# Kernel optimization log

Hardware: AMD Instinct MI355X
Metric: run time of the kernel (lower is better)

The kernel has to match this reference:

```python
import math
import jax, jax.numpy as jnp
from jax import lax

D_MODEL = 2048
BATCH = 2
SEQ = 16384
DEPTH = 4
DEC_BATCH = 8
DEC_SEQ = 4096

GDN_HEADS = 8
GDN_DK = 128
GDN_DV = 128
GDN_CONV = 3
GDN_CHUNK = 64
GDN_WIDTH = GDN_HEADS * GDN_DV
GDN_CONV_CH = 2 * GDN_HEADS * GDN_DK + GDN_HEADS * GDN_DV
SWA_HEADS = 8
SWA_KV_HEADS = 2
SWA_DH = 128
SWA_WINDOW = 128
SWA_BLOCK = 128
SWA_WIDTH = SWA_HEADS * SWA_DH
DIFF_HEADS = 8
DIFF_DH = 64
DIFF_DV = 2 * DIFF_DH
DIFF_WIDTH = DIFF_HEADS * DIFF_DV
DIFF_QBLOCK = 128
N_BRANCH = 3
BRANCH_WIDTH = GDN_WIDTH
NORM_EPS = 1e-6

IN_SIZES = (
    GDN_CONV_CH,
    GDN_WIDTH,
    2 * GDN_HEADS,
    2 * GDN_HEADS,
    SWA_HEADS * SWA_DH,
    2 * SWA_KV_HEADS * SWA_DH,
    SWA_WIDTH,
    2 * DIFF_HEADS * DIFF_DH,
    2 * DIFF_HEADS * DIFF_DH,
    DIFF_WIDTH,
    DIFF_WIDTH,
    N_BRANCH * D_MODEL,
)
IN_WIDTH = sum(IN_SIZES)


def rms_norm(x, gain):
    xf = x.astype(jnp.float32)
    y = xf * lax.rsqrt(jnp.mean(xf * xf, axis=-1, keepdims=True) + NORM_EPS)
    return (y * gain.astype(jnp.float32)).astype(x.dtype)


def l2_normalize(x):
    return x * lax.rsqrt(jnp.sum(x * x, axis=-1, keepdims=True) + NORM_EPS)


def alibi_slopes(n_heads):
    return jnp.asarray([2.0 ** (-8.0 * (h + 1) / n_heads) for h in range(n_heads)], jnp.float32)


def split_columns(a, sizes):
    idx, acc = [], 0
    for s in sizes[:-1]:
        acc += s
        idx.append(acc)
    return jnp.split(a, idx, axis=-1)


def centred_depthwise_conv(x, w):
    k = w.shape[0]
    pad = k // 2
    t = x.shape[1]
    xp = jnp.pad(x, ((0, 0), (pad, pad), (0, 0)))
    return sum(xp[:, j:j + t] * w[j] for j in range(k))


def gated_delta_chunked(q, k, v, g, beta):
    b, t, h, dk = q.shape
    dv = v.shape[-1]
    c = GDN_CHUNK
    n = t // c

    def chunks(a):
        return jnp.moveaxis(a.reshape((b, n, c, h) + a.shape[3:]), 3, 1)

    q, k, v, g, beta = chunks(q), chunks(k), chunks(v), chunks(g), chunks(beta)
    gc = jnp.cumsum(g, axis=-1)
    idx = jnp.arange(c)
    incl = idx[:, None] >= idx[None, :]
    strict = idx[:, None] > idx[None, :]
    decay = jnp.exp(jnp.where(incl, gc[..., :, None] - gc[..., None, :], -jnp.inf))
    kb = k * beta[..., None]
    low = jnp.einsum('bhncd,bhnsd->bhncs', kb, k) * decay * strict
    m = low + jnp.eye(c, dtype=jnp.float32)
    rhs = jnp.concatenate([v * beta[..., None], kb * jnp.exp(gc)[..., None]], axis=-1)
    sol = lax.linalg.triangular_solve(m, rhs, left_side=True, lower=True, unit_diagonal=True)
    u, w = sol[..., :dv], sol[..., dv:]
    qk = jnp.einsum('bhncd,bhnsd->bhncs', q, k) * decay
    q_dec = q * jnp.exp(gc)[..., None]
    g_last = gc[..., -1]
    k_dec = k * jnp.exp(g_last[..., None] - gc)[..., None]

    def step(s, xs):
        q_n, w_n, u_n, qk_n, k_n, gl_n = xs
        v_new = u_n - jnp.einsum('bhcd,bhde->bhce', w_n, s)
        o = jnp.einsum('bhcd,bhde->bhce', q_n, s) + jnp.einsum('bhcs,bhse->bhce', qk_n, v_new)
        s = s * jnp.exp(gl_n)[..., None, None] + jnp.einsum('bhcd,bhce->bhde', k_n, v_new)
        return s, o

    xs = tuple(jnp.moveaxis(a, 2, 0) for a in (q_dec, w, u, qk, k_dec, g_last))
    s0 = jnp.zeros((b, h, dk, dv), jnp.float32)
    _, o = lax.scan(step, s0, xs)
    o = jnp.moveaxis(o, 0, 2)
    return jnp.moveaxis(o, 1, 3).reshape(b, t, h, dv)


def gdn_mixer(qkv, z, beta_raw, a_raw, conv_w, a_log, dt_bias, norm_gain):
    b, t, _ = qkv.shape
    f32 = jnp.float32
    qkv = jax.nn.silu(centred_depthwise_conv(qkv, conv_w)).astype(f32)
    q, k, v = jnp.split(qkv, [GDN_HEADS * GDN_DK, 2 * GDN_HEADS * GDN_DK], axis=-1)
    q = l2_normalize(q.reshape(b, t, GDN_HEADS, GDN_DK)) * (GDN_DK ** -0.5)
    k = l2_normalize(k.reshape(b, t, GDN_HEADS, GDN_DK))
    v = v.reshape(b, t, GDN_HEADS, GDN_DV)
    beta = jax.nn.sigmoid(beta_raw.astype(f32)).reshape(b, t, 2, GDN_HEADS)
    g = -jnp.exp(a_log.astype(f32)) * jax.nn.softplus(a_raw.astype(f32).reshape(b, t, 2, GDN_HEADS) + dt_bias.astype(f32))
    o_fwd = gated_delta_chunked(q, k, v, g[:, :, 0], beta[:, :, 0])
    flip = lambda a: jnp.flip(a, axis=1)
    o_bwd = flip(gated_delta_chunked(flip(q), flip(k), flip(v), flip(g[:, :, 1]), flip(beta[:, :, 1])))
    o = rms_norm(o_fwd + o_bwd, norm_gain).astype(z.dtype)
    return o.reshape(b, t, GDN_WIDTH) * jax.nn.silu(z)


def swa_mixer(q, kv, z, q_gain, k_gain, sink):
    b, t, _ = q.shape
    h, kvh, dh, blk = SWA_HEADS, SWA_KV_HEADS, SWA_DH, SWA_BLOCK
    grp = h // kvh
    nb = t // blk
    q = rms_norm(q.reshape(b, t, h, dh), q_gain)
    k, v = jnp.split(kv, 2, axis=-1)
    k = rms_norm(k.reshape(b, t, kvh, dh), k_gain)
    v = v.reshape(b, t, kvh, dh)

    def neighbourhood(a):
        ap = jnp.pad(a, ((0, 0), (blk, blk), (0, 0), (0, 0)))
        parts = [ap[:, j * blk:j * blk + t].reshape(b, nb, blk, kvh, dh) for j in range(3)]
        return jnp.concatenate(parts, axis=2)

    kb, vb = neighbourhood(k), neighbourhood(v)
    qb = q.reshape(b, nb, blk, kvh, grp, dh)
    s = jnp.einsum('bnqkgd,bnskd->bnkgqs', qb, kb).astype(jnp.float32) * (dh ** -0.5)
    qi = jnp.arange(blk)
    si = jnp.arange(3 * blk)
    rel = si[None, :] - blk - qi[:, None]
    k_pos = jnp.arange(nb)[:, None] * blk - blk + si[None, :]
    valid = (jnp.abs(rel) <= SWA_WINDOW)[None] & ((k_pos >= 0) & (k_pos < t))[:, None, :]
    slopes = alibi_slopes(h).reshape(kvh, grp)
    s = s - slopes[:, :, None, None] * jnp.abs(rel).astype(jnp.float32)
    s = jnp.where(valid[:, None, None], s, -jnp.inf)
    sink_l = sink.astype(jnp.float32).reshape(kvh, grp)[:, :, None, None]
    mx = jnp.maximum(jnp.max(s, axis=-1, keepdims=True), sink_l)
    p = jnp.exp(s - mx)
    p = p / (jnp.sum(p, axis=-1, keepdims=True) + jnp.exp(sink_l - mx))
    o = jnp.einsum('bnkgqs,bnskd->bnqkgd', p.astype(v.dtype), vb)
    return o.reshape(b, t, SWA_WIDTH) * jax.nn.silu(z)


def diff_mixer(q, k, v, z, q_gain, k_gain, lam, norm_gain, lambda_init):
    b, t, _ = q.shape
    h, d, qbk = DIFF_HEADS, DIFF_DH, DIFF_QBLOCK
    nq = t // qbk
    q = rms_norm(q.reshape(b, t, h, 2, d), q_gain)
    k = rms_norm(k.reshape(b, t, h, 2, d), k_gain)
    v = v.reshape(b, t, h, DIFF_DV)
    lf = lam.astype(jnp.float32)
    lmbda = jnp.exp(jnp.sum(lf[0] * lf[1])) - jnp.exp(jnp.sum(lf[2] * lf[3])) + lambda_init
    slopes = alibi_slopes(h)
    k_pos = jnp.arange(t)
    qb = jnp.moveaxis(q.reshape(b, nq, qbk, h, 2, d), 1, 0)

    def block(args):
        q_blk, start = args
        s = jnp.einsum('bqhmd,bshmd->bhmqs', q_blk, k).astype(jnp.float32) * (d ** -0.5)
        q_pos = start + jnp.arange(qbk)
        dist = jnp.abs(q_pos[:, None] - k_pos[None, :]).astype(jnp.float32)
        s = s - slopes[:, None, None, None] * dist
        p = jax.nn.softmax(s, axis=-1)
        a = p[:, :, 0] - lmbda * p[:, :, 1]
        return jnp.einsum('bhqs,bshe->bqhe', a.astype(v.dtype), v)

    o = lax.map(block, (qb, jnp.arange(nq) * qbk))
    o = jnp.moveaxis(o, 0, 1).reshape(b, t, h, DIFF_DV)
    o = rms_norm(o, norm_gain) * (1.0 - lambda_init)
    return o.reshape(b, t, DIFF_WIDTH) * jax.nn.silu(z)


def encoder_layer(x, layer_idx, norm_gain, w_in, conv_w, gdn_a_log, gdn_dt_bias, gdn_norm_gain,
                  swa_q_gain, swa_k_gain, swa_sink, diff_q_gain, diff_k_gain, diff_lambda,
                  diff_norm_gain, w_branch, w_out):
    b, t, _ = x.shape
    hn = rms_norm(x, norm_gain)
    proj = hn @ w_in
    (g_qkv, g_z, g_beta, g_a, s_q, s_kv, s_z, d_q, d_k, d_v, d_z, merge) = split_columns(proj, IN_SIZES)
    y_a = gdn_mixer(g_qkv, g_z, g_beta, g_a, conv_w, gdn_a_log, gdn_dt_bias, gdn_norm_gain)
    y_b = swa_mixer(s_q, s_kv, s_z, swa_q_gain, swa_k_gain, swa_sink)
    lambda_init = 0.8 - 0.6 * math.exp(-0.3 * layer_idx)
    y_c = diff_mixer(d_q, d_k, d_v, d_z, diff_q_gain, diff_k_gain, diff_lambda, diff_norm_gain, lambda_init)
    branches = jnp.stack([y_a, y_b, y_c], axis=2)
    widened = jnp.einsum('btnc,ncd->btnd', branches, w_branch)
    gates = jax.nn.sigmoid(merge.reshape(b, t, N_BRANCH, D_MODEL))
    merged = jnp.sum(gates * widened, axis=2)
    return x + merged @ w_out


def run_trunk(x, norm_gain, w_in, conv_w, gdn_a_log, gdn_dt_bias, gdn_norm_gain, swa_q_gain,
              swa_k_gain, swa_sink, diff_q_gain, diff_k_gain, diff_lambda, diff_norm_gain, w_branch, w_out):
    for l in range(DEPTH):
        x = encoder_layer(x, l, norm_gain[l], w_in[l], conv_w[l], gdn_a_log[l], gdn_dt_bias[l],
                          gdn_norm_gain[l], swa_q_gain[l], swa_k_gain[l], swa_sink[l], diff_q_gain[l],
                          diff_k_gain[l], diff_lambda[l], diff_norm_gain[l], w_branch[l], w_out[l])
    return x


def setup_inputs(seed: int = 0) -> dict:
    key = jax.random.key(seed)
    ks = jax.random.split(key, 20)
    f32 = jnp.float32
    nrm = lambda k, shape: jax.random.normal(k, shape, f32)
    x_prompt = nrm(ks[0], (BATCH, SEQ, D_MODEL))
    x_sample = nrm(ks[1], (DEC_BATCH, DEC_SEQ, D_MODEL))
    norm_gain = 1.0 + 0.02 * nrm(ks[2], (DEPTH, D_MODEL))
    w_in = nrm(ks[3], (DEPTH, D_MODEL, IN_WIDTH)) * (D_MODEL ** -0.5)
    conv_w = nrm(ks[4], (DEPTH, GDN_CONV, GDN_CONV_CH)) * (GDN_CONV ** -0.5)
    gdn_a_log = jnp.log(jax.random.uniform(ks[5], (DEPTH, 2, GDN_HEADS), f32, 1.0, 16.0))
    dt = jnp.exp(jax.random.uniform(ks[6], (DEPTH, 2, GDN_HEADS), f32, math.log(1e-3), math.log(1e-1)))
    gdn_dt_bias = dt + jnp.log(-jnp.expm1(-dt))
    gdn_norm_gain = 1.0 + 0.02 * nrm(ks[7], (DEPTH, GDN_DV))
    swa_q_gain = 1.0 + 0.02 * nrm(ks[8], (DEPTH, SWA_DH))
    swa_k_gain = 1.0 + 0.02 * nrm(ks[9], (DEPTH, SWA_DH))
    swa_sink = 0.5 * nrm(ks[10], (DEPTH, SWA_HEADS))
    diff_q_gain = 1.0 + 0.02 * nrm(ks[11], (DEPTH, DIFF_DH))
    diff_k_gain = 1.0 + 0.02 * nrm(ks[12], (DEPTH, DIFF_DH))
    diff_lambda = 0.1 * nrm(ks[13], (DEPTH, 4, DIFF_DH))
    diff_norm_gain = 1.0 + 0.02 * nrm(ks[14], (DEPTH, DIFF_DV))
    w_branch = nrm(ks[15], (DEPTH, N_BRANCH, BRANCH_WIDTH, D_MODEL)) * (BRANCH_WIDTH ** -0.5)
    w_out = nrm(ks[16], (DEPTH, D_MODEL, D_MODEL)) * ((2.0 * DEPTH * D_MODEL) ** -0.5)
# ... rest of the reference not shown
```

## Files before the change

### kernel.hip

```cpp
#include <hip/hip_runtime.h>
#include <cstdio>
#include <cstdint>
namespace pg8 {
#define PG8_LAS __attribute__((address_space(3)))
typedef unsigned short bf16_t;
typedef short bf16x8 __attribute__((ext_vector_type(8)));
typedef float f32x4 __attribute__((ext_vector_type(4)));
typedef unsigned u32x4 __attribute__((ext_vector_type(4)));
constexpr int BM = 256, BK = 64, HALF = 128, HTB = HALF * BK * 2  , STAGE_BYTES = 8 * HTB, NXCD = 8, WGM = 8;

__host__ __device__ __forceinline__ int lds_byte(int r, int c) { const int st = (r >> 4) * 2 + (c >> 5), rr = r & 15, cc = c & 31, ob = rr * 64 + cc * 2; return st * 1024 + (ob ^ (((ob >> 9) & 1) << 5)); }
__host__ __device__ __forceinline__ void stage_rc(int b, int& R, int& C) { const int st = b / 1024, sb = b % 1024, swz = sb ^ (((sb >> 9) & 1) << 5); R = (st >> 1) * 16 + swz / 64; C = (st & 1) * 32 + (swz % 64) / 2; }
__host__ __device__ __forceinline__ int perm32(int rho) { const int n = rho >> 4, i = rho & 15; return 8 * (i >> 2) + 4 * n + (i & 3); }

struct Unit { int pm, pn; };
struct Gemm { const bf16_t* A; const bf16_t* Bt; int M, N, K; };

struct StaticOrder {
    int nM, nN, nwg, G, c;
    __host__ __device__ void init(int M, int N, int G_, int c_) { nM = M / BM; nN = N / BM; nwg = nM * nN; G = G_; c = c_; }
    __host__ __device__ bool next(int i, Unit& u) const {
        const long L = (long)i * G + c; if (L >= nwg) return false;
        int wgid = (int)L; { const int q = nwg / NXCD, r = nwg % NXCD, xcd = wgid % NXCD, off = wgid / NXCD; wgid = (xcd < r ? xcd * (q + 1) : r * (q + 1) + (xcd - r) * q) + off; }
        const int nig = WGM * nN, gid = wgid / nig, fm = gid * WGM, gsz = (nM - fm) < WGM ? (nM - fm) : WGM;
        u.pm = fm + ((wgid % nig) % gsz); u.pn = (wgid % nig) / gsz; return true;
    }
    __device__ __forceinline__ void a_ready(const Unit&) const {}
    __device__ __forceinline__ void done(const Unit&) const {}
};

typedef float f32x2_c __attribute__((ext_vector_type(2)));
typedef unsigned u32x2 __attribute__((ext_vector_type(2)));
// ... 26 lines not shown
struct EpiMerge {
    static constexpr bool PERM = true, AFTER_DRAIN = false;
    const bf16_t* G; int ldg; bf16_t* T; int ldt; bf16_t* O; int ldo;
    __device__ __forceinline__ void operator()(const f32x4 (&acc)[2][2][4][2], const Unit& u, int wr, int wc, int fr, int fq) const {
        const int n = u.pm >> 6, pm = u.pm & 63, pn = u.pn & 7;
        const int row0 = pm * BM + wr * 64 + fr, col0 = pn * BM + wc * 32 + 8 * fq;
        const bf16_t* Gn = G + n * 2048;
#pragma unroll
        for (int ai = 0; ai < 2; ++ai)
#pragma unroll
            for (int m2 = 0; m2 < 4; m2 += 2) {
                u32x4 gw[2][2], tw[2][2];
#pragma unroll
                for (int mm = 0; mm < 2; ++mm)
#pragma unroll
                    for (int bj = 0; bj < 2; ++bj) { const size_t row = (size_t)(row0 + ai * HALF + (m2 + mm) * 16); const int col = col0 + bj * HALF;
                        gw[mm][bj] = *(const u32x4*)(Gn + row * ldg + col); if (n >= 1) tw[mm][bj] = *(const u32x4*)(T + row * ldt + col); else tw[mm][bj] = (u32x4){0u, 0u, 0u, 0u}; }
#pragma unroll
                for (int mm = 0; mm < 2; ++mm)
#pragma unroll
                    for (int bj = 0; bj < 2; ++bj) { const int m = m2 + mm; const size_t row = (size_t)(row0 + ai * HALF + m * 16); const int col = col0 + bj * HALF;
                        const u32x4 g = gw[mm][bj], t = tw[mm][bj];
                        f32x4 v0 = acc[ai][bj][m][0], v1 = acc[ai][bj][m][1];
                        v0[0] = v0[0] * bflo(g.x) + bflo(t.x); v0[1] = v0[1] * bfhi(g.x) + bfhi(t.x); v0[2] = v0[2] * bflo(g.y) + bflo(t.y); v0[3] = v0[3] * bfhi(g.y) + bfhi(t.y);
                        v1[0] = v1[0] * bflo(g.z) + bflo(t.z); v1[1] = v1[1] * bfhi(g.z) + bfhi(t.z); v1[2] = v1[2] * bflo(g.w) + bflo(t.w); v1[3] = v1[3] * bfhi(g.w) + bfhi(t.w);
                        u32x4 w; w.x = cvt_pk_bf16(v0[0], v0[1]); w.y = cvt_pk_bf16(v0[2], v0[3]); w.z = cvt_pk_bf16(v1[0], v1[1]); w.w = cvt_pk_bf16(v1[2], v1[3]);
                        if (n <= 1) *(u32x4*)(T + row * ldt + col) = w; else *(u32x4*)(O + row * ldo + col) = w; }
                asm volatile("" ::: "memory"); }
    }
};
struct MergeOrder {
    StaticOrder S;
    __device__ __forceinline__ bool next(int i, Unit& u) const { const int ou = i / 3, n = i - ou * 3; Unit v; if (!S.next(ou, v)) return false; u.pm = n * 64 + v.pm; u.pn = n * 8 + v.pn; return true; }
    __device__ __forceinline__ void a_ready(const Unit&) const {}
    __device__ __forceinline__ void done(const Unit&) const {}
};
struct EpiOut {
    static constexpr bool PERM = false, AFTER_DRAIN = false;
    const float* base; float* out; int ldc; const float* gain_next; bf16_t* hn; float* rowss;
    __device__ __forceinline__ void operator()(const f32x4 (&acc)[2][2][4][2], const Unit& u, int wr, int wc, int fr, int fq) const {
        const int row0 = u.pm * BM + wr * 64 + fr, col0 = u.pn * BM + wc * 32 + 4 * fq;
        f32x4 gn[2][2];
        if (gain_next) {
#pragma unroll
            for (int bj = 0; bj < 2; ++bj)
#pragma unroll
                for (int n = 0; n < 2; ++n) gn[bj][n] = *(const f32x4*)(gain_next + col0 + bj * HALF + n * 16); }
#pragma unroll
// ... 571 lines not shown
            const LAS unsigned char* pa; const LAS unsigned char* pb;
            if (kind == 0) { const int i = idx >> 2, w = idx & 3;
                pa = lds + D1_TB + d * 18432 + (32 * i + r32) * TBP + hi * 16; pb = lds + D1_VT + (32 * w + r32) * TRP + hi * 16; }
            else { const int t = idx >> 1, i = idx & 1;
                pa = lds + D1_KT + (32 * t + r32) * TRP + hi * 16; pb = lds + D1_TB + d * 18432 + 9216 + (32 * i + r32) * TBP + hi * 16; }
            f32x16 acc = {0.f, 0.f, 0.f, 0.f, 0.f, 0.f, 0.f, 0.f, 0.f, 0.f, 0.f, 0.f, 0.f, 0.f, 0.f, 0.f};
#pragma unroll
            for (int s = 0; s < 4; ++s) acc = MFMA32(*(const LAS bf16x8*)(pa + s * 32), *(const LAS bf16x8*)(pb + s * 32), acc);
            const float sg = kind ? -1.f : 1.f;
            v4u o0, o1; o0.x = cvtpk(sg * acc[0], sg * acc[1]); o0.y = cvtpk(sg * acc[2], sg * acc[3]); o0.z = cvtpk(sg * acc[4], sg * acc[5]); o0.w = cvtpk(sg * acc[6], sg * acc[7]);
            o1.x = cvtpk(sg * acc[8], sg * acc[9]); o1.y = cvtpk(sg * acc[10], sg * acc[11]); o1.z = cvtpk(sg * acc[12], sg * acc[13]); o1.w = cvtpk(sg * acc[14], sg * acc[15]);
            if (kind == 0) { const int i = idx >> 2, w = idx & 3; unsigned char* fb = gdn_rec(ws, d, ci, h) + REC_FU + ((w * 2 + i) * 64 + lane) * 32; *(v4u*)fb = o0; *(v4u*)(fb + 16) = o1; }
            else { const int t = idx >> 1, i = idx & 1; unsigned char* fb = gdn_rec(ws, d, ci, h) + REC_FW + (((i * 4 + t) * 2) * 64 + lane) * 16; *(v4u*)fb = o0; *(v4u*)(fb + 1024) = o1; }
        }
    }
    __syncthreads();
}
__device__ __forceinline__ bf16x8 pack8(const f32x16& v, int s) {
    v4u w; w.x = cvtpk(v[8 * s + 0], v[8 * s + 1]); w.y = cvtpk(v[8 * s + 2], v[8 * s + 3]); w.z = cvtpk(v[8 * s + 4], v[8 * s + 5]); w.w = cvtpk(v[8 * s + 6], v[8 * s + 7]);
    return __builtin_bit_cast(bf16x8, w);
}
#define SCAN_BAR() do { asm volatile("s_waitcnt lgkmcnt(0)" ::: "memory"); __builtin_amdgcn_s_barrier(); asm volatile("" ::: "memory"); } while (0)
constexpr int SC_BUF = REC_BYTES;
__device__ __forceinline__ void gdn_scan_unit(LAS unsigned char* lds, unsigned char* ws, int Tp, int sq, int h, int d, int tid, int wave, int lane) {
    const int Nc = Tp / 64, cb = sq * Nc;
    bf16* ODIR = (bf16*)(ws + WS_ODIR) + (size_t)d * PASS_ROWS * 1024;
#define SC_SRC(n) ((const unsigned char*)gdn_rec(ws, d, cb + (d ? Nc - 1 - (n) : (n)), h))
    if (wave >= 4) {
        const int lt = tid - 256;
#define SC_LOAD(st, n) do { const unsigned char* src_ = SC_SRC(n); _Pragma("unroll") for (int k = 0; k < 18; ++k) st[k] = *(const v4u*)(src_ + (lt + 256 * k) * 16); } while (0)
#define SC_WRITE(st, b) do { _Pragma("unroll") for (int k = 0; k < 18; ++k) *(LAS v4u*)(lds + (b) * SC_BUF + (lt + 256 * k) * 16) = st[k]; } while (0)
        v4u s0[18], s1[18];
        SC_LOAD(s0, 0); SC_WRITE(s0, 0);
        if (1 < Nc) SC_LOAD(s1, 1);
        if (2 < Nc) SC_LOAD(s0, 2);
        SCAN_BAR();
#define SC_STEP(n, st) do { if ((n) < Nc) { if ((n) + 1 < Nc) SC_WRITE(st, ((n) + 1) & 1); if ((n) + 3 < Nc) SC_LOAD(st, (n) + 3); SCAN_BAR(); } } while (0)
#pragma unroll 1
        for (int n = 0; n < Nc; n += 2) { SC_STEP(n, s1); SC_STEP(n + 1, s0); }
#undef SC_STEP
#undef SC_WRITE
#undef SC_LOAD
    } else {
        const int w = wave, r32 = lane & 31, hi = lane >> 5;
        f32x16 S[4];
#pragma unroll
        for (int t = 0; t < 4; ++t)
#pragma unroll
            for (int r = 0; r < 16; ++r) S[t][r] = 0.f;
        const __amdgpu_buffer_rsrc_t orsrc = __builtin_amdgcn_make_buffer_rsrc((void*)(ODIR + (size_t)(sq * Tp) * 1024 + h * 128 + 32 * w), 0, 0x7fffffff, 0x00020000);
        SCAN_BAR();
#pragma unroll 1
        for (int n = 0; n < Nc; ++n) {
            const LAS unsigned char* buf = lds + (n & 1) * SC_BUF + lane * 16;
            const float gam = *(const LAS float*)(lds + (n & 1) * SC_BUF + REC_GAM);
#define LDF(off) (*(const LAS bf16x8*)(buf + (off)))
#define FWO(i, t, s) (REC_FW + (((i) * 4 + (t)) * 2 + (s)) * 1024)
#define FQO(i, t, s) (REC_FQ + (((i) * 4 + (t)) * 2 + (s)) * 1024)
#define FKO(t, ip, s) (REC_FK + (((t) * 2 + (ip)) * 2 + (s)) * 1024)
#define FQKO(i, ip, s) (REC_FQK + (((i) * 2 + (ip)) * 2 + (s)) * 1024)
            bf16x8 A[8], B[8];
#pragma unroll
            for (int e = 0; e < 8; ++e) { A[e] = LDF(FWO(e & 1, e >> 2, (e >> 1) & 1)); B[e] = LDF(FWO(e & 1, 2 + (e >> 2), (e >> 1) & 1)); }
            v4u ua[2], ub[2];
#pragma unroll
            for (int i = 0; i < 2; ++i) { const LAS v4u* pu = (const LAS v4u*)(lds + (n & 1) * SC_BUF + REC_FU + ((w * 2 + i) * 64 + lane) * 32); ua[i] = pu[0]; ub[i] = pu[1]; }
            __builtin_amdgcn_sched_barrier(0);
// ... 136 lines not shown
__device__ __forceinline__ int diff_radius(float bnat, int h) {
    const float slope_n = exp2f(-(float)(h + 1));
    const float dn = (2.0f * bnat + logf(2.0f / (1.0f - expf(-slope_n))) + 22.18f) / slope_n;
    return (dn < 1.0e6f) ? (int)dn + 1 : 1000000;
}
struct AttnParams { const float* q_gain; const float* sink; const float* lam; const float* norm_gain; float bnat; };
#define KSWZ64(row, colB) ((row) * 128 + ((colB) ^ ((((row) >> 1) & 7) << 4)))

template <int MODE, bool FIXED>
__device__ __forceinline__ void attn_unit(LAS unsigned char* lds, unsigned char* ws, const AttnParams& P, int l, int Tp, int sq, int h, int qb, int part, int np, int pslot, int tid, int wave, int lane) {
    constexpr int NPASS_M = MODE ? 2 : 1, NDD = MODE ? 4 : 8;
    const bf16* PROJ = (const bf16*)(ws + WS_PROJ);
    const int r32 = lane & 31, hi = lane >> 5;
    const int seq0 = sq * Tp, q0 = qb * 256;
    const int qcol = MODE ? C_DQ + h * 128 : C_SQ + h * 128;
    const int kcol = MODE ? C_DK + h * 128 : C_SKV + (h >> 2) * 128;
    const int vcol = MODE ? C_DV + h * 128 : C_SKV + 256 + (h >> 2) * 128;
    const int zcol = MODE ? C_DZ + h * 128 : C_SZ + h * 128;
    int jlo = 0, jhi = Tp / 64;
    const float slope_n = exp2f(-(float)(h + 1)), slope2 = slope_n * LOG2E;
    if (MODE == 0) { jlo = (q0 - 128) / 64; if (jlo < 0) jlo = 0; const int e = (q0 + 384) / 64; if (e < jhi) jhi = e; }
    else {
        float bn = P.bnat; asm volatile("" : "+v"(bn));
        const int dk = diff_radius(bn, h);
        const int a = q0 - dk; jlo = a > 0 ? (a >> 6) : 0; const int e = ((q0 + 255 + dk) >> 6) + 1; if (e < jhi) jhi = e;
        if (np > 1) { const int len = (jhi - jlo + np - 1) / np; jlo += part * len; const int e2 = jlo + len; if (e2 < jhi) jhi = e2; }
    }
    LAS unsigned char* V_lds = lds + AT_V; LAS unsigned char* K_lds = lds + AT_K;
    LAS float* wsf = (LAS float*)(lds + AT_WS) + wave * 64; LAS float* li_l = wsf; LAS float* al_l = wsf + 32;
    float* park = (float*)(ws + WS_PARK) + ((size_t)(blockIdx.x * NWAVES + wave) * 64 + lane) * 64;
    const float qposh = (float)(q0 + wave * 32 + r32 - 4 * hi);
    const int vb0 = (int)(uintptr_t)V_lds + v_rd_base(lane);
    const int sr = tid >> 4, sc = (tid & 15) * 8, vst0 = v_st(sr, sc), vst1 = v_st(32 + sr, sc);
    const int kr1 = tid >> 3, kc1 = (tid & 7) * 8;
    f32x16 o[4]; float l_reg = 0.f;
#pragma unroll 1
    for (int mp = 0; mp < NPASS_M; ++mp) {
        bf16x8 qr[NDD];
        {
            const bf16* qp = PROJ + (size_t)(seq0 + q0 + wave * 32 + r32) * LDP + qcol + mp * 64 + hi * 8;
            float qf[NDD][8]; float ss = 0.f;
#pragma unroll
            for (int d0 = 0; d0 < NDD; ++d0) { const v4u w = *(const v4u*)(qp + d0 * 16);
                qf[d0][0] = bflo(w.x); qf[d0][1] = bfhi(w.x); qf[d0][2] = bflo(w.y); qf[d0][3] = bfhi(w.y); qf[d0][4] = bflo(w.z); qf[d0][5] = bfhi(w.z); qf[d0][6] = bflo(w.w); qf[d0][7] = bfhi(w.w);
#pragma unroll
                for (int e = 0; e < 8; ++e) ss += qf[d0][e] * qf[d0][e]; }
            ss = half_sum(ss);
            const float rs = MODE ? (1.0f / sqrtf(ss * (1.0f / 64.0f) + NORM_EPS)) * (0.125f * LOG2E) : (1.0f / sqrtf(ss * (1.0f / 128.0f) + NORM_EPS)) * (0.08838834764831845f * LOG2E);
#pragma unroll
            for (int d0 = 0; d0 < NDD; ++d0) { const float* g = P.q_gain + d0 * 16 + hi * 8;
                const f32x4 ga = *(const f32x4*)g, gb = *(const f32x4*)(g + 4);
                v4u w; w.x = cvtpk(qf[d0][0] * rs * ga.x, qf[d0][1] * rs * ga.y); w.y = cvtpk(qf[d0][2] * rs * ga.z, qf[d0][3] * rs * ga.w);
                w.z = cvtpk(qf[d0][4] * rs * gb.x, qf[d0][5] * rs * gb.y); w.w = cvtpk(qf[d0][6] * rs * gb.z, qf[d0][7] * rs * gb.w);
// ... 47 lines not shown
#undef TILE
#undef SLOAD
#undef SWRITE
        asm volatile("s_waitcnt lgkmcnt(0)" ::: "memory"); __builtin_amdgcn_s_barrier(); asm volatile("" ::: "memory");
        if (MODE == 1 && pslot >= 0) {
            float* po = (float*)(ws + WS_PART) + ((size_t)(pslot * 2 + mp) * 256 + wave * 32 + 4 * hi) * 128 + r32;
#pragma unroll
            for (int g = 0; g < 4; ++g) { float* pg = po + g * 8 * 128; asm volatile("" : "+v"(pg));
#pragma unroll
                for (int e = 0; e < 4; ++e)
#pragma unroll
                    for (int d = 0; d < 4; ++d) pg[e * 128 + d * 32] = o[d][4 * g + e]; }
            if (hi == 0) ((float*)(ws + WS_PARTL))[(pslot * 2 + mp) * 256 + wave * 32 + r32] = l_reg;
        } else
        if (MODE == 1 && mp == 0) {
            if (hi == 0) li_l[r32] = l_reg;
            asm volatile("s_waitcnt lgkmcnt(0)" ::: "memory");
#pragma unroll
            for (int r4 = 0; r4 < 4; ++r4) { float rl[4];
#pragma unroll
                for (int e = 0; e < 4; ++e) rl[e] = 1.0f / li_l[crow(4 * r4 + e, hi)];
#pragma unroll
                for (int d = 0; d < 4; ++d) { f32x4 t; t.x = o[d][4 * r4] * rl[0]; t.y = o[d][4 * r4 + 1] * rl[1]; t.z = o[d][4 * r4 + 2] * rl[2]; t.w = o[d][4 * r4 + 3] * rl[3];
                    *(f32x4*)(park + d * 16 + 4 * r4) = t; } }
            asm volatile("s_waitcnt lgkmcnt(0)" ::: "memory");
        }
    }
    if (MODE == 1 && pslot >= 0) return;
    float lam = 0.f; int ll_ = l; asm volatile("" : "+s"(ll_)); const float lin = 0.8f - 0.6f * expf(-0.3f * (float)ll_);
    if (MODE == 1) { const float a = P.lam[lane] * P.lam[64 + lane], bq = P.lam[128 + lane] * P.lam[192 + lane]; lam = expf(wave_sum(a)) - expf(wave_sum(bq)) + lin; }
    LAS float* ost = (LAS float*)(lds + AT_OST + wave * AT_OST_W);
    {
        if (hi == 0) li_l[r32] = l_reg;
        asm volatile("s_waitcnt lgkmcnt(0)" ::: "memory");
#pragma unroll
        for (int r4 = 0; r4 < 4; ++r4) { float rl[4];
#pragma unroll
            for (int e = 0; e < 4; ++e) rl[e] = 1.0f / li_l[crow(4 * r4 + e, hi)];
#pragma unroll
            for (int d = 0; d < 4; ++d) { f32x4 pk = {0.f, 0.f, 0.f, 0.f}; if (MODE == 1) pk = *(const f32x4*)(park + d * 16 + 4 * r4);
#pragma unroll
                for (int e = 0; e < 4; ++e) { float v = o[d][4 * r4 + e] * rl[e]; if (MODE == 1) v = pk[e] - lam * v;
                    ost[crow(4 * r4 + e, hi) * 132 + d * 32 + r32] = v; } } }
    }
    asm volatile("s_waitcnt lgkmcnt(0)" ::: "memory");
    {
        const int row = lane >> 1, half = lane & 1;
        const LAS f32x4* src = (const LAS f32x4*)(ost + row * 132 + half * 64);
        float v[64];
#pragma unroll
        for (int k = 0; k < 16; ++k) { const f32x4 t = src[k]; v[4 * k] = t.x; v[4 * k + 1] = t.y; v[4 * k + 2] = t.z; v[4 * k + 3] = t.w; }
        const size_t grow = (size_t)(seq0 + q0 + wave * 32 + row);
        float rs = 1.f;
        if (MODE == 1) { float ss = 0.f;
#pragma unroll
            for (int e = 0; e < 64; ++e) ss += v[e] * v[e];
            ss += xshfl<1>(ss); rs = (1.0f / sqrtf(ss * (1.0f / 128.0f) + NORM_EPS)) * (1.0f - lin); }
        const v4u* zp = (const v4u*)(PROJ + grow * LDP + zcol + half * 64);
        bf16* yb = (bf16*)(ws + WS_Y + (MODE ? 2 : 1) * SZ_Y1) + grow * 1024 + h * 128 + half * 64;
#pragma unroll
        for (int k = 0; k < 8; ++k) { const v4u zw = zp[k];
            const float z[8] = {bflo(zw.x), bfhi(zw.x), bflo(zw.y), bfhi(zw.y), bflo(zw.z), bfhi(zw.z), bflo(zw.w), bfhi(zw.w)};
            float y[8];
#pragma unroll
            for (int e = 0; e < 8; ++e) { float g = 1.f; if (MODE == 1) g = P.norm_gain[half * 64 + 8 * k + e]; y[e] = v[8 * k + e] * rs * g * silu_f(z[e]); }
            v4u w; w.x = cvtpk(y[0], y[1]); w.y = cvtpk(y[2], y[3]); w.z = cvtpk(y[4], y[5]); w.w = cvtpk(y[6], y[7]);
            *(v4u*)(yb + 8 * k) = w; }
    }
    asm volatile("s_waitcnt lgkmcnt(0)" ::: "memory"); __builtin_amdgcn_s_barrier(); asm volatile("" ::: "memory");
}
#ifndef ONLY_PHASE
#define ONLY_PHASE -1
#endif
#ifndef ONLY_SUB
#define ONLY_SUB -1
#endif
#define PH4_ON(k) (ONLY_SUB < 0 || ONLY_SUB == (k))
#define PH_ON(k) (ONLY_PHASE < 0 || ONLY_PHASE == (k))
#ifndef DUP_PHASE
#define DUP_PHASE -1
#endif
#define NREP(k) ((DUP_PHASE == (k)) ? 2 : 1)
#ifndef MK_PER_PHASE
#define MK_PER_PHASE 0
#endif
constexpr int N_ITER = DEPTH * NPASS, PH_PER_IT = 7, N_PHASES = 1 + N_ITER * PH_PER_IT;
struct Args { const float* in[17]; float* out; unsigned char* ws; int ph_lo, ph_hi; };
#define WG_SYNC_LDS() do { asm volatile("s_waitcnt lgkmcnt(0)" ::: "memory"); __builtin_amdgcn_s_barrier(); asm volatile("" ::: "memory"); } while (0)

__global__ void __launch_bounds__(NTHREADS, 2) fwd_kernel(Args args) {
    extern __shared__ __attribute__((aligned(16))) unsigned char lds_raw[];
    LAS unsigned char* lds = (LAS unsigned char*)lds_raw;
    volatile LAS unsigned* MISC = (volatile LAS unsigned*)(lds + MISC_OFF);
    const int tid0 = threadIdx.x;
    const int G = gridDim.x, bx = blockIdx.x, ngw = G * NWAVES;
    unsigned char* ws = args.ws;
    unsigned* ctl = (unsigned*)(ws + WS_CTL);
    if (tid0 < 128) MISC[tid0] = 0u;
    __syncthreads();
    XcdBarrier bar; bar.bar = ctl + CW_BAR; bar.x = 0; bar.st = nullptr;
    if (!MK_PER_PHASE) bar = xcd_barrier_post(ctl + CW_BAR, MISC + 8);
    const int lo = args.ph_lo, hi = args.ph_hi;
#define IN(k) (lo <= (k) && (k) < hi)
#define LAUNDER_TID() int tid = tid0; asm volatile("" : "+v"(tid)); const int lane = tid & 63, wave = __builtin_amdgcn_readfirstlane(tid >> 6), gw = bx * NWAVES + wave; (void)lane; (void)gw
#define TBR(i) __builtin_amdgcn_readfirstlane((int)TB[i])
// ... 31 lines not shown
#define diff_q_gain INP(11)
#define diff_k_gain INP(12)
#define diff_lambda INP(13)
#define diff_norm_gain INP(14)
#define w_branch INP(15)
#define w_out INP(16)

    if (PH_ON(0) && IN(0)) { LAUNDER_TID(); phase_prologue(lds, w_in, w_branch, w_out, ws, gw, ngw, wave, lane); __syncthreads(); }
    SEAM(0);

    bf16* HN = (bf16*)(ws + WS_HN); bf16* PROJ = (bf16*)(ws + WS_PROJ); bf16* MRG = (bf16*)(ws + WS_MRG);
#pragma unroll 1
    for (int it = 0; it < N_ITER; ++it) {
        const int l = it >> 2, p = it & 3, pb = 1 + it * PH_PER_IT;
        const int Tp = (p < 2) ? 16384 : 4096, nseq = PASS_ROWS / Tp;
#define XIN() ((l == 0) ? ((p < 2) ? x_prompt + (size_t)p * PASS_ROWS * DM : x_sample + (size_t)(p - 2) * PASS_ROWS * DM) : (const float*)args.out + (size_t)p * PASS_ROWS * DM)

        bf16* HNp = HN + (size_t)p * PASS_ROWS * DM; float* RSp = (float*)(ws + WS_ROWSS) + (size_t)l * NTOK + (size_t)p * PASS_ROWS;
        if (PH_ON(1) && IN(pb + 0) && l == 0) { LAUNDER_TID(); const float* xin = XIN(); const float* ng = norm_gain; for (int m = gw; m < PASS_ROWS; m += ngw) rms_row(xin + (size_t)m * DM, ng, HNp + (size_t)m * DM, RSp + m, lane); }
        if (l == 0) SEAM(pb + 0);
        if (PH_ON(2) && IN(pb + 1)) for (int rep = 0; rep < NREP(2); ++rep) {
            if (rep) xcd_barrier(bar);
            pg8::Gemm g{HNp, (const bf16*)(ws + WS_WIN + (size_t)l * SZ_WIN_L), PASS_ROWS, NPROJ, DM}; pg8::StaticOrder S; S.init(PASS_ROWS, NPROJ, G, bx);
            pg8::EpiProj E{PROJ, LDP, C_GATE / 256, C_BA / 256, RSp, 1.0f / DM, NORM_EPS};
            pg8::gemm_phase<pg8::EpiProj, pg8::StaticOrder, true, true>(lds, g, S, E);
        }
        SEAM(pb + 1);
        if (PH_ON(3) && IN(pb + 2)) {
            LAUNDER_TID();
            { const float* cw = conv_w; const float* al = a_log; const float* db = dt_bias;
              for (int rep = 0; rep < NREP(3); ++rep) for (int u = bx; u < 2048; u += G) gdn_prep_unit(lds, ws, cw, al, db, l, Tp, u >> 3, u & 7, tid, wave, lane); }
            { const float* skg = swa_k_gain + l * 128; const float* dkg = diff_k_gain + l * 64;
              for (int m = gw; m < PASS_ROWS; m += ngw) knorm_row(PROJ + (size_t)m * LDP, skg, dkg, lane); }
        }
        SEAM(pb + 2);
        if (PH_ON(4) && IN(pb + 3)) for (int rep = 0; rep < ((DUP_PHASE == 4 || DUP_PHASE == 5 || DUP_PHASE == 8 || DUP_PHASE == 9) ? 2 : 1); ++rep) {
            if (rep) xcd_barrier(bar);
            const int nchain = nseq * 16, nqb = Tp / 256, nblk = nseq * 8 * nqb;
            float bd, bs;
            const float* dqg = diff_q_gain + l * 64; const float* sqg = swa_q_gain + l * 128;
            { int ln_ = tid0; asm volatile("" : "+v"(ln_)); const int ln = ln_ & 63; const float* dkg = diff_k_gain + l * 64; const float* skg = swa_k_gain + l * 128;
              float gq = fabsf(dqg[ln]), gk = fabsf(dkg[ln]);
              float sq_ = fmaxf(fabsf(sqg[ln]), fabsf(sqg[64 + ln])), sk_ = fmaxf(fabsf(skg[ln]), fabsf(skg[64 + ln]));
              gq = wave_max(gq); gk = wave_max(gk); sq_ = wave_max(sq_); sk_ = wave_max(sk_);
              bd = 8.0f * gq * gk * 1.02f; bs = 11.3137085f * sq_ * sk_ * 1.02f; }
            const bool fixd = (bd * LOG2E < 60.f) && (bd == bd), fixs = (bs * LOG2E < 60.f) && (bs == bs);
#define UNIFORM_F(x) __builtin_bit_cast(float, __builtin_amdgcn_readfirstlane(__builtin_bit_cast(int, (float)(x))))
            AttnParams PD{dqg, nullptr, diff_lambda + l * 256, diff_norm_gain + l * 128, UNIFORM_F(bd)};
            AttnParams PS{sqg, swa_sink + l * 8, nullptr, nullptr, UNIFORM_F(bs)};
            DIFF_TABLE(bd, fixd);
            const int ndiff = TBR(T_NDF);
            const int item_lo = (rep == 1 && DUP_PHASE == 8) ? nchain : ((rep == 1 && DUP_PHASE == 9) ? nchain + ndiff : 0);
            const int total = (rep == 1 && DUP_PHASE == 5) ? nchain : ((rep == 1 && DUP_PHASE == 8) ? nchain + ndiff : nchain + ndiff + nblk);
#pragma unroll 1
            for (;;) {
                LAUNDER_TID();
                if (tid == 0) MISC[0] = __hip_atomic_fetch_add(ctl + CW_QUEUE + it * 64 + rep * 32, 1u, __ATOMIC_RELAXED, __HIP_MEMORY_SCOPE_AGENT);
                __syncthreads();
                const int item = __builtin_amdgcn_readfirstlane((int)MISC[0]) + item_lo;
                __syncthreads();
                if (item >= total) break;
                if (PH4_ON(0) && item < nchain) { gdn_scan_unit(lds, ws, Tp, item >> 4, (item >> 1) & 7, item & 1, tid, wave, lane); }
                else if (PH4_ON(1) && item < nchain + ndiff) { const int u = item - nchain, per = nseq * nqb;
                    const int g = u / per, un = u - g * per, e = TBR(T_GT + g), hh = e & 0xff, part = (e >> 8) & 0xff, np = e >> 16, sq = un / nqb, qb = un - sq * nqb;
                    const int pslot = (np > 1) ? TBR(T_PB + hh) + un * np + part : -1;
                    if (fixd) attn_unit<1, true>(lds, ws, PD, l, Tp, sq, hh, qb, part, np, pslot, tid, wave, lane); else attn_unit<1, false>(lds, ws, PD, l, Tp, sq, hh, qb, 0, 1, -1, tid, wave, lane); }
                else if (PH4_ON(2)) { const int u = item - nchain - ndiff;
                    if (fixs) attn_unit<0, true>(lds, ws, PS, l, Tp, u / (8 * nqb), (u / nqb) & 7, u % nqb, 0, 1, -1, tid, wave, lane); else attn_unit<0, false>(lds, ws, PS, l, Tp, u / (8 * nqb), (u / nqb) & 7, u % nqb, 0, 1, -1, tid, wave, lane); }
                __syncthreads();
            }
        }
        SEAM(pb + 3);
        if (PH_ON(5) && IN(pb + 4)) {
            LAUNDER_TID();
            const bf16* OD = (const bf16*)(ws + WS_ODIR);
            const float* gng = gdn_norm_gain + l * 128;
            for (int m = gw; m < PASS_ROWS; m += ngw)
                gdn_final_row(OD + (size_t)m * 1024, OD + (size_t)(PASS_ROWS + m) * 1024, PROJ + (size_t)m * LDP + C_GZ, gng, (bf16*)(ws + WS_Y) + (size_t)m * 1024, lane);
            { DIFF_BOUND(bdf); const bool fixf = (bdf * LOG2E < 60.f) && (bdf == bdf);
              DIFF_TABLE(bdf, fixf);
              const float* dl = diff_lambda + l * 256; const float* dng = diff_norm_gain + l * 128;
              const float lin = 0.8f - 0.6f * expf(-0.3f * (float)l);
              const float lam = expf(wave_sum(dl[lane] * dl[64 + lane])) - expf(wave_sum(dl[128 + lane] * dl[192 + lane])) + lin;
              const int nqb = Tp / 256;
              for (int hh = 7; hh >= 0; --hh) { const int np = TBR(T_NPH + hh); if (np <= 1) continue; const int pb0 = TBR(T_PB + hh);
                  for (int m = gw; m < PASS_ROWS; m += ngw) { const int sq = m / Tp, t = m - sq * Tp, qb = t >> 8, rr = t & 255;
                      diff_final_row(ws, pb0 + (sq * nqb + qb) * np, np, rr, lam, lin, PROJ + (size_t)m * LDP + C_DZ + hh * 128, dng, (bf16*)(ws + WS_Y + 2 * SZ_Y1) + (size_t)m * 1024 + hh * 128, lane); } } }
        }
        SEAM(pb + 4);
// ... 74 lines not shown
```

Baseline: 35.73 ms.

## Split GDN scan per half, tighten diff-attn radius, retune swizzle and park layout

```diff
diff --git a/kernel.hip b/kernel.hip
--- a/kernel.hip
+++ b/kernel.hip
@@ -7,7 +7,7 @@
 typedef short bf16x8 __attribute__((ext_vector_type(8)));
 typedef float f32x4 __attribute__((ext_vector_type(4)));
 typedef unsigned u32x4 __attribute__((ext_vector_type(4)));
-constexpr int BM = 256, BK = 64, HALF = 128, HTB = HALF * BK * 2  , STAGE_BYTES = 8 * HTB, NXCD = 8, WGM = 8;
+constexpr int BM = 256, BK = 64, HALF = 128, HTB = HALF * BK * 2  , STAGE_BYTES = 8 * HTB, NXCD = 8, WGM = 4;
 
 __host__ __device__ __forceinline__ int lds_byte(int r, int c) { const int st = (r >> 4) * 2 + (c >> 5), rr = r & 15, cc = c & 31, ob = rr * 64 + cc * 2; return st * 1024 + (ob ^ (((ob >> 9) & 1) << 5)); }
 __host__ __device__ __forceinline__ void stage_rc(int b, int& R, int& C) { const int st = b / 1024, sb = b % 1024, swz = sb ^ (((sb >> 9) & 1) << 5); R = (st >> 1) * 16 + swz / 64; C = (st & 1) * 32 + (swz % 64) / 2; }
@@ -80,8 +80,8 @@
                     for (int bj = 0; bj < 2; ++bj) { const int m = m2 + mm; const size_t row = (size_t)(row0 + ai * HALF + m * 16); const int col = col0 + bj * HALF;
                         const u32x4 g = gw[mm][bj], t = tw[mm][bj];
                         f32x4 v0 = acc[ai][bj][m][0], v1 = acc[ai][bj][m][1];
-                        v0[0] = v0[0] * bflo(g.x) + bflo(t.x); v0[1] = v0[1] * bfhi(g.x) + bfhi(t.x); v0[2] = v0[2] * bflo(g.y) + bflo(t.y); v0[3] = v0[3] * bfhi(g.y) + bfhi(t.y);
-                        v1[0] = v1[0] * bflo(g.z) + bflo(t.z); v1[1] = v1[1] * bfhi(g.z) + bfhi(t.z); v1[2] = v1[2] * bflo(g.w) + bflo(t.w); v1[3] = v1[3] * bfhi(g.w) + bfhi(t.w);
+                        v0[0] = v0[0] * sigmoid_f(bflo(g.x)) + bflo(t.x); v0[1] = v0[1] * sigmoid_f(bfhi(g.x)) + bfhi(t.x); v0[2] = v0[2] * sigmoid_f(bflo(g.y)) + bflo(t.y); v0[3] = v0[3] * sigmoid_f(bfhi(g.y)) + bfhi(t.y);
+                        v1[0] = v1[0] * sigmoid_f(bflo(g.z)) + bflo(t.z); v1[1] = v1[1] * sigmoid_f(bfhi(g.z)) + bfhi(t.z); v1[2] = v1[2] * sigmoid_f(bflo(g.w)) + bflo(t.w); v1[3] = v1[3] * sigmoid_f(bfhi(g.w)) + bfhi(t.w);
                         u32x4 w; w.x = cvt_pk_bf16(v0[0], v0[1]); w.y = cvt_pk_bf16(v0[2], v0[3]); w.z = cvt_pk_bf16(v1[0], v1[1]); w.w = cvt_pk_bf16(v1[2], v1[3]);
                         if (n <= 1) *(u32x4*)(T + row * ldt + col) = w; else *(u32x4*)(O + row * ldo + col) = w; }
                 asm volatile("" ::: "memory"); }
@@ -699,15 +699,15 @@
 }
 #define SCAN_BAR() do { asm volatile("s_waitcnt lgkmcnt(0)" ::: "memory"); __builtin_amdgcn_s_barrier(); asm volatile("" ::: "memory"); } while (0)
 constexpr int SC_BUF = REC_BYTES;
-__device__ __forceinline__ void gdn_scan_unit(LAS unsigned char* lds, unsigned char* ws, int Tp, int sq, int h, int d, int tid, int wave, int lane) {
+__device__ __forceinline__ void gdn_scan_unit(LAS unsigned char* lds, unsigned char* ws, int Tp, int sq, int h, int d, int half, int tid, int wave, int lane) {
     const int Nc = Tp / 64, cb = sq * Nc;
     bf16* ODIR = (bf16*)(ws + WS_ODIR) + (size_t)d * PASS_ROWS * 1024;
 #define SC_SRC(n) ((const unsigned char*)gdn_rec(ws, d, cb + (d ? Nc - 1 - (n) : (n)), h))
-    if (wave >= 4) {
-        const int lt = tid - 256;
-#define SC_LOAD(st, n) do { const unsigned char* src_ = SC_SRC(n); _Pragma("unroll") for (int k = 0; k < 18; ++k) st[k] = *(const v4u*)(src_ + (lt + 256 * k) * 16); } while (0)
-#define SC_WRITE(st, b) do { _Pragma("unroll") for (int k = 0; k < 18; ++k) *(LAS v4u*)(lds + (b) * SC_BUF + (lt + 256 * k) * 16) = st[k]; } while (0)
-        v4u s0[18], s1[18];
+    if (wave >= 2) {
+        const int lt = tid - 128;
+#define SC_LOAD(st, n) do { const unsigned char* src_ = SC_SRC(n); _Pragma("unroll") for (int k = 0; k < 12; ++k) st[k] = *(const v4u*)(src_ + (lt + 384 * k) * 16); } while (0)
+#define SC_WRITE(st, b) do { _Pragma("unroll") for (int k = 0; k < 12; ++k) *(LAS v4u*)(lds + (b) * SC_BUF + (lt + 384 * k) * 16) = st[k]; } while (0)
+        v4u s0[12], s1[12];
         SC_LOAD(s0, 0); SC_WRITE(s0, 0);
         if (1 < Nc) SC_LOAD(s1, 1);
         if (2 < Nc) SC_LOAD(s0, 2);
@@ -719,7 +719,7 @@
 #undef SC_WRITE
 #undef SC_LOAD
     } else {
-        const int w = wave, r32 = lane & 31, hi = lane >> 5;
+        const int w = half * 2 + wave, r32 = lane & 31, hi = lane >> 5;
         f32x16 S[4];
 #pragma unroll
         for (int t = 0; t < 4; ++t)
@@ -902,13 +902,33 @@
     if (MODE == 0) { jlo = (q0 - 128) / 64; if (jlo < 0) jlo = 0; const int e = (q0 + 384) / 64; if (e < jhi) jhi = e; }
     else {
         float bn = P.bnat; asm volatile("" : "+v"(bn));
-        const int dk = diff_radius(bn, h);
+        float smin = 1.0e30f;
+        { const bf16* qp = PROJ + (size_t)(seq0 + q0 + wave * 32 + r32) * LDP + qcol + hi * 8; const bf16* kp = PROJ + (size_t)(seq0 + q0 + wave * 32 + r32) * LDP + kcol + hi * 8;
+#pragma unroll
+          for (int mq = 0; mq < 2; ++mq) { float ss = 0.f, dot = 0.f;
+#pragma unroll
+              for (int d0 = 0; d0 < 4; ++d0) { const v4u wq = *(const v4u*)(qp + mq * 64 + d0 * 16), wk = *(const v4u*)(kp + mq * 64 + d0 * 16);
+                  const float* g = P.q_gain + d0 * 16 + hi * 8; const f32x4 ga = *(const f32x4*)g, gb = *(const f32x4*)(g + 4);
+                  const float q8[8] = {bflo(wq.x), bfhi(wq.x), bflo(wq.y), bfhi(wq.y), bflo(wq.z), bfhi(wq.z), bflo(wq.w), bfhi(wq.w)};
+                  const float k8[8] = {bflo(wk.x), bfhi(wk.x), bflo(wk.y), bfhi(wk.y), bflo(wk.z), bfhi(wk.z), bflo(wk.w), bfhi(wk.w)};
+                  const float g8[8] = {ga.x, ga.y, ga.z, ga.w, gb.x, gb.y, gb.z, gb.w};
+#pragma unroll
+                  for (int e = 0; e < 8; ++e) { ss += q8[e] * q8[e]; dot += q8[e] * g8[e] * k8[e]; } }
+              ss = half_sum(ss); dot = half_sum(dot);
+              smin = fminf(smin, dot * (1.0f / sqrtf(ss * (1.0f / 64.0f) + NORM_EPS)) * 0.125f); }
+          smin = -wave_max(-smin);
+          LAS float* sm = (LAS float*)(lds + AT_WS) + 512;
+          if (lane == 0) sm[wave] = smin;
+          asm volatile("s_waitcnt lgkmcnt(0)" ::: "memory"); __builtin_amdgcn_s_barrier(); asm volatile("" ::: "memory");
+          smin = fminf(fminf(fminf(sm[0], sm[1]), fminf(sm[2], sm[3])), fminf(fminf(sm[4], sm[5]), fminf(sm[6], sm[7]))); }
+        float beff = 0.5f * (bn - smin + 0.1f); if (!(beff < bn)) beff = bn;
+        const int dk = diff_radius(beff, h);
         const int a = q0 - dk; jlo = a > 0 ? (a >> 6) : 0; const int e = ((q0 + 255 + dk) >> 6) + 1; if (e < jhi) jhi = e;
         if (np > 1) { const int len = (jhi - jlo + np - 1) / np; jlo += part * len; const int e2 = jlo + len; if (e2 < jhi) jhi = e2; }
     }
     LAS unsigned char* V_lds = lds + AT_V; LAS unsigned char* K_lds = lds + AT_K;
     LAS float* wsf = (LAS float*)(lds + AT_WS) + wave * 64; LAS float* li_l = wsf; LAS float* al_l = wsf + 32;
-    float* park = (float*)(ws + WS_PARK) + ((size_t)(blockIdx.x * NWAVES + wave) * 64 + lane) * 64;
+    float* park = (float*)(ws + WS_PARK) + (size_t)(blockIdx.x * NWAVES + wave) * 4096 + lane * 4;
     const float qposh = (float)(q0 + wave * 32 + r32 - 4 * hi);
     const int vb0 = (int)(uintptr_t)V_lds + v_rd_base(lane);
     const int sr = tid >> 4, sc = (tid & 15) * 8, vst0 = v_st(sr, sc), vst1 = v_st(32 + sr, sc);
@@ -1002,7 +1022,7 @@
                 for (int e = 0; e < 4; ++e) rl[e] = 1.0f / li_l[crow(4 * r4 + e, hi)];
 #pragma unroll
                 for (int d = 0; d < 4; ++d) { f32x4 t; t.x = o[d][4 * r4] * rl[0]; t.y = o[d][4 * r4 + 1] * rl[1]; t.z = o[d][4 * r4 + 2] * rl[2]; t.w = o[d][4 * r4 + 3] * rl[3];
-                    *(f32x4*)(park + d * 16 + 4 * r4) = t; } }
+                    *(f32x4*)(park + (d * 4 + r4) * 256) = t; } }
             asm volatile("s_waitcnt lgkmcnt(0)" ::: "memory");
         }
     }
@@ -1018,7 +1038,7 @@
 #pragma unroll
             for (int e = 0; e < 4; ++e) rl[e] = 1.0f / li_l[crow(4 * r4 + e, hi)];
 #pragma unroll
-            for (int d = 0; d < 4; ++d) { f32x4 pk = {0.f, 0.f, 0.f, 0.f}; if (MODE == 1) pk = *(const f32x4*)(park + d * 16 + 4 * r4);
+            for (int d = 0; d < 4; ++d) { f32x4 pk = {0.f, 0.f, 0.f, 0.f}; if (MODE == 1) pk = *(const f32x4*)(park + (d * 4 + r4) * 256);
 #pragma unroll
                 for (int e = 0; e < 4; ++e) { float v = o[d][4 * r4 + e] * rl[e]; if (MODE == 1) v = pk[e] - lam * v;
                     ost[crow(4 * r4 + e, hi) * 132 + d * 32 + r32] = v; } } }
@@ -1061,6 +1081,9 @@
 #define DUP_PHASE -1
 #endif
 #define NREP(k) ((DUP_PHASE == (k)) ? 2 : 1)
+#ifndef DUP_PASSES
+#define DUP_PASSES 15
+#endif
 #ifndef MK_PER_PHASE
 #define MK_PER_PHASE 0
 #endif
@@ -1138,7 +1161,7 @@
         if (PH_ON(2) && IN(pb + 1)) for (int rep = 0; rep < NREP(2); ++rep) {
             if (rep) xcd_barrier(bar);
             pg8::Gemm g{HNp, (const bf16*)(ws + WS_WIN + (size_t)l * SZ_WIN_L), PASS_ROWS, NPROJ, DM}; pg8::StaticOrder S; S.init(PASS_ROWS, NPROJ, G, bx);
-            pg8::EpiProj E{PROJ, LDP, C_GATE / 256, C_BA / 256, RSp, 1.0f / DM, NORM_EPS};
+            pg8::EpiProj E{PROJ, LDP, 0, 0, RSp, 1.0f / DM, NORM_EPS};
             pg8::gemm_phase<pg8::EpiProj, pg8::StaticOrder, true, true>(lds, g, S, E);
         }
         SEAM(pb + 1);
@@ -1150,9 +1173,12 @@
               for (int m = gw; m < PASS_ROWS; m += ngw) knorm_row(PROJ + (size_t)m * LDP, skg, dkg, lane); }
         }
         SEAM(pb + 2);
-        if (PH_ON(4) && IN(pb + 3)) for (int rep = 0; rep < ((DUP_PHASE == 4 || DUP_PHASE == 5 || DUP_PHASE == 8 || DUP_PHASE == 9) ? 2 : 1); ++rep) {
+#if DUP_PHASE == 10
+        for (int xb = 0; xb < 5; ++xb) xcd_barrier(bar);
+#endif
+        if (PH_ON(4) && IN(pb + 3)) for (int rep = 0; rep < (((DUP_PHASE == 4 || DUP_PHASE == 5 || DUP_PHASE == 8 || DUP_PHASE == 9 || DUP_PHASE == 11) && (DUP_PASSES >> p & 1)) ? 2 : 1); ++rep) {
             if (rep) xcd_barrier(bar);
-            const int nchain = nseq * 16, nqb = Tp / 256, nblk = nseq * 8 * nqb;
+            const int nchain = nseq * 32, nqb = Tp / 256, nblk = nseq * 8 * nqb;
             float bd, bs;
             const float* dqg = diff_q_gain + l * 64; const float* sqg = swa_q_gain + l * 128;
             { int ln_ = tid0; asm volatile("" : "+v"(ln_)); const int ln = ln_ & 63; const float* dkg = diff_k_gain + l * 64; const float* skg = swa_k_gain + l * 128;
@@ -1166,8 +1192,8 @@
             AttnParams PS{sqg, swa_sink + l * 8, nullptr, nullptr, UNIFORM_F(bs)};
             DIFF_TABLE(bd, fixd);
             const int ndiff = TBR(T_NDF);
-            const int item_lo = (rep == 1 && DUP_PHASE == 8) ? nchain : ((rep == 1 && DUP_PHASE == 9) ? nchain + ndiff : 0);
-            const int total = (rep == 1 && DUP_PHASE == 5) ? nchain : ((rep == 1 && DUP_PHASE == 8) ? nchain + ndiff : nchain + ndiff + nblk);
+            const int item_lo = (rep == 1 && (DUP_PHASE == 8 || DUP_PHASE == 11)) ? nchain : ((rep == 1 && DUP_PHASE == 9) ? nchain + ndiff : 0);
+            const int total = (rep == 1 && DUP_PHASE == 5) ? nchain : ((rep == 1 && (DUP_PHASE == 8 || DUP_PHASE == 11)) ? nchain + ndiff : nchain + ndiff + nblk);
 #pragma unroll 1
             for (;;) {
                 LAUNDER_TID();
@@ -1176,11 +1202,12 @@
                 const int item = __builtin_amdgcn_readfirstlane((int)MISC[0]) + item_lo;
                 __syncthreads();
                 if (item >= total) break;
-                if (PH4_ON(0) && item < nchain) { gdn_scan_unit(lds, ws, Tp, item >> 4, (item >> 1) & 7, item & 1, tid, wave, lane); }
+                if (PH4_ON(0) && item < nchain) { gdn_scan_unit(lds, ws, Tp, item >> 5, (item >> 2) & 7, (item >> 1) & 1, item & 1, tid, wave, lane); }
                 else if (PH4_ON(1) && item < nchain + ndiff) { const int u = item - nchain, per = nseq * nqb;
                     const int g = u / per, un = u - g * per, e = TBR(T_GT + g), hh = e & 0xff, part = (e >> 8) & 0xff, np = e >> 16, sq = un / nqb, qb = un - sq * nqb;
                     const int pslot = (np > 1) ? TBR(T_PB + hh) + un * np + part : -1;
-                    if (fixd) attn_unit<1, true>(lds, ws, PD, l, Tp, sq, hh, qb, part, np, pslot, tid, wave, lane); else attn_unit<1, false>(lds, ws, PD, l, Tp, sq, hh, qb, 0, 1, -1, tid, wave, lane); }
+                    const bool pe_ = (DUP_PHASE == 11 && rep == 1);
+                    if (fixd) attn_unit<1, true>(lds, ws, PD, l, Tp, sq, hh, qb, pe_ ? 999999 : part, pe_ ? 1000000 : np, pe_ ? PART_SLOTS - 1 : pslot, tid, wave, lane); else if (DUP_PHASE < 0) attn_unit<1, false>(lds, ws, PD, l, Tp, sq, hh, qb, 0, 1, -1, tid, wave, lane); }
                 else if (PH4_ON(2)) { const int u = item - nchain - ndiff;
                     if (fixs) attn_unit<0, true>(lds, ws, PS, l, Tp, u / (8 * nqb), (u / nqb) & 7, u % nqb, 0, 1, -1, tid, wave, lane); else attn_unit<0, false>(lds, ws, PS, l, Tp, u / (8 * nqb), (u / nqb) & 7, u % nqb, 0, 1, -1, tid, wave, lane); }
                 __syncthreads();
```

Result: faster. 34.64 ms (-3.0%).
